# Optimization experiments

Measured on AMD Instinct MI355X. Metric: run time of the kernel, lower is better.

Reference implementation:

```python
"""Hybrid decoder block: parallel head groups (stick-breaking attention heads + multi-scale
causal pooling channel groups) sharing one combined input projection and one output
projection, followed by a dense SwiGLU FFN. Both sub-layers use sandwich RMSNorm and
adaLN shift/scale/gate conditioning from a per-sequence vector c.

Inputs:  x (BATCH, SEQ, D_MODEL), c (BATCH, D_MODEL), per-layer weights stacked on a DEPTH axis.
Output:  (BATCH, SEQ, D_MODEL)
"""
import math
import jax, jax.numpy as jnp
from jax import lax

D_MODEL = 1024
BATCH = 16
SEQ = 2048
DEPTH = 1

MIX_WIDTH = D_MODEL
SB_WIDTH = D_MODEL // 2
SB_HEADS = 8
SB_HEAD_DIM = SB_WIDTH // SB_HEADS
POOL_WIDTH = MIX_WIDTH - SB_WIDTH
POOL_WINDOWS = (2, 4, 8, 16)
POOL_GROUPS = len(POOL_WINDOWS)
POOL_GROUP_DIM = POOL_WIDTH // POOL_GROUPS
IN_WIDTH = 3 * SB_WIDTH + POOL_WIDTH
D_FF = -(-8 * D_MODEL // (3 * 256)) * 256
Q_BLOCK = 128
N_MOD = 6
EPS = 1e-6


def rmsnorm(x, g):
    xf = x.astype(jnp.float32)
    y = xf * lax.rsqrt(jnp.mean(xf * xf, axis=-1, keepdims=True) + EPS)
    return (y * g.astype(jnp.float32)).astype(x.dtype)


def stick_breaking_attention(q, k, v):
    """q, k, v: (B, H, S, dh). Strictly causal stick-breaking attention, 128-query blocks.
    logA[t,s] = logsigmoid(z_ts) + sum_{s<j<t} logsigmoid(-z_tj), z = q.k / sqrt(dh)."""
    S = q.shape[2]
    inv_sqrt = 1.0 / math.sqrt(q.shape[-1])
    outs = []
    for i in range(S // Q_BLOCK):
        L = (i + 1) * Q_BLOCK
        qb = q[:, :, i * Q_BLOCK:L].astype(jnp.float32)
        kb = k[:, :, :L].astype(jnp.float32)
        vb = v[:, :, :L].astype(jnp.float32)
        z = jnp.einsum('bhqd,bhkd->bhqk', qb, kb) * inv_sqrt
        t_idx = i * Q_BLOCK + jnp.arange(Q_BLOCK)[:, None]
        s_idx = jnp.arange(L)[None, :]
        mask = s_idx < t_idx
        log1m = jnp.where(mask, -jax.nn.softplus(z), 0.0)
        after = lax.cumsum(log1m, axis=3, reverse=True) - log1m
        logw = jax.nn.log_sigmoid(z) + after
        w = jnp.where(mask, jnp.exp(jnp.where(mask, logw, 0.0)), 0.0)
        outs.append(jnp.einsum('bhqk,bhkd->bhqd', w, vb))
    return jnp.concatenate(outs, axis=2).astype(v.dtype)


def pooling_mixer(u, w_pool, pool_scale):
    """u: (B, S, POOL_WIDTH). Group g takes the trailing mean over POOL_WINDOWS[g]
    positions (cumulative-sum form, shorter window at the start) minus the token itself,
    then a per-group linear map and a per-channel scale."""
    B, S, P = u.shape
    uf = u.astype(jnp.float32)
    cs = jnp.concatenate([jnp.zeros((B, 1, P), jnp.float32), jnp.cumsum(uf, axis=1)], axis=1)
    t = jnp.arange(S)
    parts = []
    for g, win in enumerate(POOL_WINDOWS):
        sl = slice(g * POOL_GROUP_DIM, (g + 1) * POOL_GROUP_DIM)
        lo = jnp.maximum(t + 1 - win, 0)
        cnt = (t + 1 - lo).astype(jnp.float32)
        csg = cs[..., sl]
        mean = (csg[:, 1:] - csg[:, lo]) / cnt[None, :, None]
        parts.append(mean - uf[..., sl])
    pooled = jnp.stack(parts, axis=2)
    y = jnp.einsum('bsgc,gcd->bsgd', pooled, w_pool.astype(jnp.float32)).reshape(B, S, P)
    return (y * pool_scale.astype(jnp.float32)).astype(u.dtype)


def setup_inputs(seed: int = 0) -> dict:
    key = jax.random.key(seed)
    ks = jax.random.split(key, 16)
    f32 = jnp.float32

    def nrm(k, shape, fan_in):
        return jax.random.normal(k, shape, f32) * fan_in ** -0.5

    def gain(k):
        return 1.0 + 0.05 * jax.random.normal(k, (DEPTH, D_MODEL), f32)

    return {
        "x": jax.random.normal(ks[0], (BATCH, SEQ, D_MODEL), f32),
        "c": jax.random.normal(ks[1], (BATCH, D_MODEL), f32),
        "w_cond": nrm(ks[2], (DEPTH, D_MODEL, N_MOD * D_MODEL), D_MODEL),
        "b_cond": 0.01 * jax.random.normal(ks[3], (DEPTH, N_MOD * D_MODEL), f32),
        "g_mix_pre": gain(ks[4]),
        "g_mix_post": gain(ks[5]),
        "w_in": nrm(ks[6], (DEPTH, D_MODEL, IN_WIDTH), D_MODEL),
        "w_pool": nrm(ks[7], (DEPTH, POOL_GROUPS, POOL_GROUP_DIM, POOL_GROUP_DIM), POOL_GROUP_DIM),
        "pool_scale": 1.0 + 0.1 * jax.random.normal(ks[8], (DEPTH, POOL_WIDTH), f32),
        "w_out": nrm(ks[9], (DEPTH, MIX_WIDTH, D_MODEL), MIX_WIDTH),
        "g_ffn_pre": gain(ks[10]),
        "g_ffn_post": gain(ks[11]),
        "w_gate": nrm(ks[12], (DEPTH, D_MODEL, D_FF), D_MODEL),
        "w_up": nrm(ks[13], (DEPTH, D_MODEL, D_FF), D_MODEL),
        "w_down": nrm(ks[14], (DEPTH, D_FF, D_MODEL), D_FF),
    }


def reference(x, c, w_cond, b_cond, g_mix_pre, g_mix_post, w_in, w_pool, pool_scale,
              w_out, g_ffn_pre, g_ffn_post, w_gate, w_up, w_down):
    B, S, D = x.shape
    for l in range(DEPTH):
        mod = jax.nn.silu(c) @ w_cond[l] + b_cond[l]
        shift_m, scale_m, gate_m, shift_f, scale_f, gate_f = [
            m[:, None, :] for m in jnp.split(mod, N_MOD, axis=-1)]

        h = rmsnorm(x, g_mix_pre[l]) * (1.0 + scale_m) + shift_m
        proj = h @ w_in[l]
        q, k, v, u = jnp.split(proj, [SB_WIDTH, 2 * SB_WIDTH, 3 * SB_WIDTH], axis=-1)
        to_heads = lambda a: a.reshape(B, S, SB_HEADS, SB_HEAD_DIM).transpose(0, 2, 1, 3)
        attn = stick_breaking_attention(to_heads(q), to_heads(k), to_heads(v))
        attn = attn.transpose(0, 2, 1, 3).reshape(B, S, SB_WIDTH)
        pool = pooling_mixer(u, w_pool[l], pool_scale[l])
        mix = jnp.concatenate([attn, pool], axis=-1) @ w_out[l]
        x = x + gate_m * rmsnorm(mix, g_mix_post[l])

        h = rmsnorm(x, g_ffn_pre[l]) * (1.0 + scale_f) + shift_f
        f = (jax.nn.silu(h @ w_gate[l]) * (h @ w_up[l])) @ w_down[l]
        x = x + gate_f * rmsnorm(f, g_ffn_post[l])
    return x
```

## Files before the change

### kernel.hip

```cpp
#include <hip/hip_runtime.h>
#include <hip/hip_cooperative_groups.h>
#include <cstdio>
#include <cstdint>
namespace cg = cooperative_groups;
namespace pg8 {
#define PG8_LAS __attribute__((address_space(3)))
typedef unsigned short bf16_t;
typedef short bf16x8 __attribute__((ext_vector_type(8)));
typedef float f32x4 __attribute__((ext_vector_type(4)));
typedef unsigned u32x4 __attribute__((ext_vector_type(4)));
constexpr int BM = 256, BK = 64, HALF = 128, HTB = HALF * BK * 2  , STAGE_BYTES = 8 * HTB, NXCD = 8, WGM = 8;

__host__ __device__ __forceinline__ int lds_byte(int r, int c) { const int st = (r >> 4) * 2 + (c >> 5), rr = r & 15, cc = c & 31, ob = rr * 64 + cc * 2; return st * 1024 + (ob ^ (((ob >> 9) & 1) << 5)); }
__host__ __device__ __forceinline__ void stage_rc(int b, int& R, int& C) { const int st = b / 1024, sb = b % 1024, swz = sb ^ (((sb >> 9) & 1) << 5); R = (st >> 1) * 16 + swz / 64; C = (st & 1) * 32 + (swz % 64) / 2; }
__host__ __device__ __forceinline__ int perm32(int rho) { const int n = rho >> 4, i = rho & 15; return 8 * (i >> 2) + 4 * n + (i & 3); }

struct Unit { int pm, pn; };
struct Gemm { const bf16_t* A; const bf16_t* Bt; int M, N, K; };

struct StaticOrder {
    int nM, nN, nwg, G, c;
    __host__ __device__ void init(int M, int N, int G_, int c_) { nM = M / BM; nN = N / BM; nwg = nM * nN; G = G_; c = c_; }
    __host__ __device__ bool next(int i, Unit& u) const {
        const long L = (long)i * G + c; if (L >= nwg) return false;
// ... 169 lines not shown
            PG8_WAIT_V(8); PG8_WAIT_L(0); PG8_BAR; PG8_MMA(0, 0, At, B0); PG8_MMA(0, 1, At, B1); PG8_BAR; PG8_SCHED;
            PG8_LDA(At, 1, 1); PG8_STAGE(PG8_SB(1, 0), b3, voffB); PG8_STAGE(PG8_SB(1, 1), b3 + hstep, voffB); PG8_STAGE(PG8_SA(1, 0), a3, voffA);
            PG8_WAIT_V(8); PG8_WAIT_L(0); PG8_BAR; PG8_MMA(1, 0, At, B0); PG8_MMA(1, 1, At, B1); PG8_BAR; PG8_SCHED;
            } else {
            PG8_LDB(B0, 0, 0); PG8_SCHED; PG8_LDA(At, 0, 0); PG8_STAGE(PG8_SA(1, 1), a1 + hstep, voffA);
            PG8_WAIT_L(8); PG8_BAR; PG8_WAIT_L(0); PG8_MMA(0, 0, At, B0); PG8_BAR; PG8_SCHED;
            PG8_LDB(B1, 0, 1); PG8_STAGE(PG8_SB(0, 0), b2, voffB);
            PG8_BAR; PG8_WAIT_L(0); PG8_MMA(0, 1, At, B1); PG8_BAR;
            PG8_LDA(At, 0, 1); PG8_STAGE(PG8_SA(0, 0), a2, voffA);
            PG8_BAR; PG8_WAIT_L(0); PG8_MMA(1, 0, At, B0); PG8_BAR; PG8_SCHED;
            PG8_STAGE(PG8_SB(0, 1), b2 + hstep, voffB);
            PG8_WAIT_V(6); PG8_BAR; PG8_MMA(1, 1, At, B1); PG8_BAR;
            PG8_LDB(B0, 1, 0); PG8_SCHED; PG8_LDA(At, 1, 0); PG8_STAGE(PG8_SA(0, 1), a2 + hstep, voffA);
            PG8_WAIT_L(8); PG8_BAR; PG8_WAIT_L(0); PG8_MMA(0, 0, At, B0); PG8_BAR; PG8_SCHED;
            PG8_LDB(B1, 1, 1); PG8_STAGE(PG8_SB(1, 0), b3, voffB);
            PG8_BAR; PG8_WAIT_L(0); PG8_MMA(0, 1, At, B1); PG8_BAR;
            PG8_LDA(At, 1, 1); PG8_STAGE(PG8_SA(1, 0), a3, voffA);
            PG8_BAR; PG8_WAIT_L(0); PG8_MMA(1, 0, At, B0); PG8_BAR; PG8_SCHED;
            PG8_STAGE(PG8_SB(1, 1), b3 + hstep, voffB);
            PG8_WAIT_V(6); PG8_BAR; PG8_MMA(1, 1, At, B1); PG8_BAR;
            }
        }
        if constexpr (ALIGN_EPI) { if (wr == 0) PG8_BAR; }
        if constexpr (!Epi::AFTER_DRAIN) { E(acc, cur, wr, wc, fr, fq); S.done(cur); }
        if (!has_next) break;
#pragma unroll
        for (int a = 0; a < 2; ++a)
#pragma unroll
            for (int b = 0; b < 2; ++b)
#pragma unroll
                for (int m = 0; m < 4; ++m)
#pragma unroll
                    for (int n = 0; n < 2; ++n) acc[a][b][m][n] = (f32x4){0.f, 0.f, 0.f, 0.f};
        cur = nxt; cA = nA; cB = nB; ++ui;
        if constexpr (ALIGN_EPI) { if (wr == 1) PG8_BAR; }
    }
    PG8_WAIT_V(0);
    if constexpr (!ALIGN_EPI) { if (wr == 0) PG8_BAR; }
    PG8_BAR;
    if constexpr (Epi::AFTER_DRAIN) { E.fused(acc, cur, wr, wc, fr, fq, lds, wid, lane); S.done(cur); }
#undef PG8_SA
#undef PG8_SB
#undef PG8_STAGE
#undef PG8_LDA
#undef PG8_LDB
#undef PG8_MMA
#undef PG8_WAIT_V
#undef PG8_WAIT_L
#undef PG8_BAR
#undef PG8_SCHED
}
}

#ifndef PG8_SP2
#define PG8_SP2 true
#endif
#ifndef PG8_ALIGN
#define PG8_ALIGN true
#endif

constexpr int BATCH = 16, SEQ = 2048, D = 1024, M = BATCH * SEQ;
constexpr int NH = 8, HD = 64, SBW = 512, PW = 512, DFF = 2816, NMOD = 6;
constexpr int PROJ_LD = 1536;
constexpr float EPS = 1e-6f;
constexpr float C2 = 0.125f * 1.4426950408889634f;
constexpr int NWAVES = 8;
#ifndef DUP
#define DUP 0
#endif
constexpr size_t MiB = 1u << 20;
constexpr size_t WS_MOD = 0;
constexpr size_t WS_CTL = 512 * 1024, CTL_BYTES = 16384;
constexpr size_t WS_WIN = 1 * MiB;
constexpr size_t WS_WO = 5 * MiB;
constexpr size_t WS_WGU = 7 * MiB;
constexpr size_t WS_WD = 18 * MiB;
constexpr size_t WS_H = 24 * MiB;
constexpr size_t WS_MIX = 88 * MiB;
constexpr size_t WS_PROJ = 152 * MiB;
constexpr size_t WS_VT = 248 * MiB;
constexpr size_t WS_CAT = 280 * MiB;
constexpr size_t WS_ACT = 152 * MiB;
constexpr size_t WS_X1 = 344 * MiB;
constexpr size_t WS_END = 408 * MiB;
static_assert(WS_ACT + (size_t)M * DFF * 2 <= WS_END, "ws map");
constexpr int LDS_BYTES = 147456;

#define GAS __attribute__((address_space(1)))
#define LAS __attribute__((address_space(3)))
typedef unsigned short bf16;
typedef unsigned v4u __attribute__((ext_vector_type(4)));
typedef unsigned v2u __attribute__((ext_vector_type(2)));
typedef float f32x4 __attribute__((ext_vector_type(4)));
typedef float f32x16 __attribute__((ext_vector_type(16)));
typedef short bf16x8 __attribute__((ext_vector_type(8)));
typedef float f32x2_t __attribute__((ext_vector_type(2))); typedef __bf16 bf16x2_t __attribute__((ext_vector_type(2)));
__device__ __forceinline__ unsigned pk2(float lo, float hi) { f32x2_t v = {lo, hi}; bf16x2_t b = __builtin_convertvector(v, bf16x2_t); return __builtin_bit_cast(unsigned, b); }
__device__ __forceinline__ float bf_lo(unsigned w) { return __uint_as_float(w << 16); }
__device__ __forceinline__ float bf_hi(unsigned w) { return __uint_as_float(w & 0xffff0000u); }
__device__ __forceinline__ float wave_sum(float v) {
#pragma unroll
    for (int o = 1; o < 64; o <<= 1) v += __shfl_xor(v, o);
    return v;
}

struct Params {
    const float *x, *c, *w_cond, *b_cond, *g_mix_pre, *g_mix_post, *w_in, *w_pool, *pool_scale, *w_out, *g_ffn_pre, *g_ffn_post, *w_gate, *w_up, *w_down;
    float* out; unsigned char* ws; int use_cg_sync; int pad;
};

__device__ __forceinline__ void transpose_item(const float* W, int ldw, bf16* WT, int ldt, int k0, int n0, int drow0, LAS float* scr, int lane) {
#pragma unroll
    for (int i = 0; i < 32; ++i) { const int kk = 2 * i + (lane >> 5); scr[kk * 33 + (lane & 31)] = W[(size_t)(k0 + kk) * ldw + n0 + (lane & 31)]; }
    asm volatile("s_waitcnt lgkmcnt(0)" ::: "memory");
    const int c = lane & 7;
#pragma unroll
    for (int j = 0; j < 4; ++j) { const int n = (lane >> 3) + 8 * j; const LAS float* s = scr + (8 * c) * 33 + n;
        v4u o; o.x = pk2(s[0 * 33], s[1 * 33]); o.y = pk2(s[2 * 33], s[3 * 33]); o.z = pk2(s[4 * 33], s[5 * 33]); o.w = pk2(s[6 * 33], s[7 * 33]);
        *(v4u*)(WT + (size_t)(drow0 + n) * ldt + k0 + 8 * c) = o; }
    asm volatile("s_waitcnt lgkmcnt(0)" ::: "memory");
}

__device__ __forceinline__ void p0_prologue(const Params& P, LAS unsigned char* lds, int tid, int lane, int wave, int mode = 3) {
    LAS float* sc = (LAS float*)lds;
    LAS float* red = (LAS float*)(lds + 65536);
    float* mod = (float*)(P.ws + WS_MOD);
    for (int i = tid; i < BATCH * D; i += NWAVES * 64) { const int b = i >> 10, k = i & 1023; const float v = P.c[i]; sc[k * 16 + b] = v / (1.0f + __expf(-v)); }
    __syncthreads();
    if (mode & 1) for (int cgp = blockIdx.x; cgp < (NMOD * D) / 24; cgp += gridDim.x) {
        const int col0 = 24 * cgp;
        if (tid < 504) {
            const int ci = tid % 24, kg = tid / 24;
            float acc[16];
#pragma unroll
            for (int b = 0; b < 16; ++b) acc[b] = 0.f;
            const float* wp = P.w_cond + col0 + ci;
#pragma unroll 16
            for (int k = kg; k < D; k += 21) {
                const float w = wp[(size_t)k * (NMOD * D)];
                const LAS f32x4* s4 = (const LAS f32x4*)(sc + k * 16);
#pragma unroll
                for (int q = 0; q < 4; ++q) { const f32x4 s = s4[q]; acc[4 * q + 0] += s[0] * w; acc[4 * q + 1] += s[1] * w; acc[4 * q + 2] += s[2] * w; acc[4 * q + 3] += s[3] * w; }
            }
#pragma unroll
            for (int b = 0; b < 16; ++b) red[(kg * 24 + ci) * 16 + b] = acc[b];
        }
        __syncthreads();
        if (tid < 384) { const int ci = tid >> 4, b = tid & 15; float s = 0.f;
#pragma unroll
            for (int kg = 0; kg < 21; ++kg) s += red[(kg * 24 + ci) * 16 + b];
            mod[b * (NMOD * D) + col0 + ci] = s + P.b_cond[col0 + ci]; }
        __syncthreads();
    }
    LAS float* scr = (LAS float*)(lds + wave * 16384);
    const int gw = blockIdx.x * NWAVES + wave, NGW = gridDim.x * NWAVES;
    bf16* WinT = (bf16*)(P.ws + WS_WIN); bf16* WoT = (bf16*)(P.ws + WS_WO); bf16* WguT = (bf16*)(P.ws + WS_WGU); bf16* WdT = (bf16*)(P.ws + WS_WD);
    constexpr int I_IN = 16 * 64, I_O = 8 * 32, I_G = 16 * 88, I_D = 44 * 32, I_E = 16 * 64;
    constexpr int NITEMS = I_IN + I_O + 2 * I_G + I_D + I_E;
    if (mode & 2) for (int it = gw; it < NITEMS; it += NGW) {
        int r = it;
        if (r < I_IN) { const int kb = r >> 6, nb = r & 63, n0 = nb * 32; const int sec = n0 >> 9;
            const int drow = (sec == 2) ? 1536 + (n0 - 1024) : (sec == 3) ? 1024 + (n0 - 1536) : n0;
            transpose_item(P.w_in, 2048, WinT, 1024, kb * 64, n0, drow, scr, lane); continue; } r -= I_IN;
        if (r < I_O) { const int kb = r >> 5, nb = r & 31; transpose_item(P.w_out, 1024, WoT, 1024, kb * 64, nb * 32, nb * 32, scr, lane); continue; } r -= I_O;
        if (r < I_G) { const int kb = r / 88, nb = r % 88, n0 = nb * 32; transpose_item(P.w_gate, DFF, WguT, 1024, kb * 64, n0, (n0 >> 7) * 256 + (n0 & 127), scr, lane); continue; } r -= I_G;
        if (r < I_G) { const int kb = r / 88, nb = r % 88, n0 = nb * 32; transpose_item(P.w_up, DFF, WguT, 1024, kb * 64, n0, (n0 >> 7) * 256 + 128 + (n0 & 127), scr, lane); continue; } r -= I_G;
        if (r < I_D) { const int kb = r >> 5, nb = r & 31; transpose_item(P.w_down, 1024, WdT, DFF, kb * 64, nb * 32, nb * 32, scr, lane); continue; } r -= I_D;
        {
            const int nb = r & 15, kc = r >> 4, g = kc >> 4, kl0 = (kc & 15) * 8, n = nb * 64 + lane;
            float acc[8];
#pragma unroll
            for (int i = 0; i < 8; ++i) acc[i] = 0.f;
            const float* wpp = P.w_pool + (size_t)g * 128 * 128 + (size_t)kl0 * 128;
            const float* wop = P.w_out + (size_t)(512 + g * 128) * 1024 + n;
            const float* psp = P.pool_scale + g * 128;
#pragma unroll 16
            for (int c = 0; c < 128; ++c) { const float wo = wop[(size_t)c * 1024] * psp[c];
#pragma unroll
                for (int i = 0; i < 8; ++i) acc[i] += wpp[i * 128 + c] * wo; }
            v4u o; o.x = pk2(acc[0], acc[1]); o.y = pk2(acc[2], acc[3]); o.z = pk2(acc[4], acc[5]); o.w = pk2(acc[6], acc[7]);
            *(v4u*)(WoT + (size_t)n * 1024 + 512 + g * 128 + kl0) = o;
        }
    }
}

__device__ __forceinline__ f32x4 unpack_bf4(v2u w) { return (f32x4){bf_lo(w.x), bf_hi(w.x), bf_lo(w.y), bf_hi(w.y)}; }
__device__ __forceinline__ float sumsq4(const f32x4 (&v)[4]) { float ss = 0.f;
#pragma unroll
    for (int j = 0; j < 4; ++j) ss += (v[j][0] * v[j][0] + v[j][1] * v[j][1]) + (v[j][2] * v[j][2] + v[j][3] * v[j][3]);
    return ss; }
constexpr int NPF = 3;
__device__ __forceinline__ void p1_rows(const Params& P, int lane, int wave) {
    const int gw = blockIdx.x * NWAVES + wave, NGW = gridDim.x * NWAVES;
    const float* mod = (const float*)(P.ws + WS_MOD); bf16* H = (bf16*)(P.ws + WS_H);
    for (int ch = gw; ch < M / 16; ch += NGW) {
        const int r0 = ch * 16, b = r0 / SEQ; const float* mb = mod + (size_t)b * (NMOD * D);
        const f32x4* xb = (const f32x4*)(P.x + (size_t)r0 * D) + lane;
        f32x4 ring[NPF + 1][4];
#pragma unroll
        for (int r = 0; r < NPF; ++r)
#pragma unroll
            for (int j = 0; j < 4; ++j) ring[r][j] = xb[(size_t)r * (D / 4) + 64 * j];
        f32x4 a[4], sh[4];
#pragma unroll
        for (int j = 0; j < 4; ++j) { const int c0 = 4 * lane + 256 * j; const f32x4 g = *(const f32x4*)(P.g_mix_pre + c0), scl = *(const f32x4*)(mb + D + c0); a[j] = g * (scl + 1.0f); sh[j] = *(const f32x4*)(mb + c0); }
#pragma unroll 1
        for (int rb = 0; rb < 16; rb += NPF + 1)
#pragma unroll
        for (int rk = 0; rk < NPF + 1; ++rk) { const int r = rb + rk;
            if (r + NPF < 16) {
#pragma unroll
                for (int j = 0; j < 4; ++j) ring[(rk + NPF) % (NPF + 1)][j] = xb[(size_t)(r + NPF) * (D / 4) + 64 * j]; }
            const f32x4 (&v)[4] = ring[rk];
            const float rstd = 1.0f / sqrtf(wave_sum(sumsq4(v)) * (1.0f / D) + EPS);
            v2u* o8 = (v2u*)(H + (size_t)(r0 + r) * D) + lane;
#pragma unroll
            for (int j = 0; j < 4; ++j) { const f32x4 y = v[j] * rstd * a[j] + sh[j]; v2u w; w.x = pk2(y[0], y[1]); w.y = pk2(y[2], y[3]); o8[64 * j] = w; }
        }
    }
}
__device__ __forceinline__ void p5_rows(const Params& P, int lane, int wave) {
    const int gw = blockIdx.x * NWAVES + wave, NGW = gridDim.x * NWAVES;
    const float* mod = (const float*)(P.ws + WS_MOD); bf16* H = (bf16*)(P.ws + WS_H); const bf16* MIX = (const bf16*)(P.ws + WS_MIX);
    for (int ch = gw; ch < M / 16; ch += NGW) {
        const int r0 = ch * 16, b = r0 / SEQ; const float* mb = mod + (size_t)b * (NMOD * D);
        const f32x4* xb = (const f32x4*)(P.x + (size_t)r0 * D) + lane; const v2u* mbp = (const v2u*)(MIX + (size_t)r0 * D) + lane;
        f32x4 rx[NPF + 1][4]; v2u rm[NPF + 1][4];
#pragma unroll
        for (int r = 0; r < NPF; ++r)
#pragma unroll
            for (int j = 0; j < 4; ++j) { rm[r][j] = mbp[(size_t)r * (D / 4) + 64 * j]; rx[r][j] = xb[(size_t)r * (D / 4) + 64 * j]; }
        f32x4 gm[4], a[4], sh[4];
#pragma unroll
        for (int j = 0; j < 4; ++j) { const int c0 = 4 * lane + 256 * j;
            gm[j] = *(const f32x4*)(mb + 2 * D + c0) * *(const f32x4*)(P.g_mix_post + c0);
            a[j] = *(const f32x4*)(P.g_ffn_pre + c0) * (*(const f32x4*)(mb + 4 * D + c0) + 1.0f); sh[j] = *(const f32x4*)(mb + 3 * D + c0); }
#pragma unroll 1
        for (int rb = 0; rb < 16; rb += NPF + 1)
#pragma unroll
        for (int rk = 0; rk < NPF + 1; ++rk) { const int r = rb + rk;
            if (r + NPF < 16) {
#pragma unroll
                for (int j = 0; j < 4; ++j) { rm[(rk + NPF) % (NPF + 1)][j] = mbp[(size_t)(r + NPF) * (D / 4) + 64 * j]; rx[(rk + NPF) % (NPF + 1)][j] = xb[(size_t)(r + NPF) * (D / 4) + 64 * j]; } }
            const size_t row = (size_t)(r0 + r);
            f32x4 mv[4], xv[4];
#pragma unroll
            for (int j = 0; j < 4; ++j) { mv[j] = unpack_bf4(rm[rk][j]); xv[j] = rx[rk][j]; }
            const float rstd = 1.0f / sqrtf(wave_sum(sumsq4(mv)) * (1.0f / D) + EPS);
#pragma unroll
            for (int j = 0; j < 4; ++j) xv[j] = xv[j] + gm[j] * (mv[j] * rstd);
            const float rstd2 = 1.0f / sqrtf(wave_sum(sumsq4(xv)) * (1.0f / D) + EPS);
            v2u* x8 = (v2u*)((bf16*)(P.ws + WS_X1) + row * D) + lane; v2u* o8 = (v2u*)(H + row * D) + lane;
#pragma unroll
            for (int j = 0; j < 4; ++j) { v2u xw; xw.x = pk2(xv[j][0], xv[j][1]); xw.y = pk2(xv[j][2], xv[j][3]); x8[64 * j] = xw;
                const f32x4 y = xv[j] * rstd2 * a[j] + sh[j]; v2u w; w.x = pk2(y[0], y[1]); w.y = pk2(y[2], y[3]); o8[64 * j] = w; }
        }
    }
}
__device__ __forceinline__ void p8_rows(const Params& P, int lane, int wave) {
    const int gw = blockIdx.x * NWAVES + wave, NGW = gridDim.x * NWAVES;
    const float* mod = (const float*)(P.ws + WS_MOD); const bf16* FB = (const bf16*)(P.ws + WS_MIX); const bf16* X1 = (const bf16*)(P.ws + WS_X1);
    for (int ch = gw; ch < M / 16; ch += NGW) {
        const int r0 = ch * 16, b = r0 / SEQ; const float* mb = mod + (size_t)b * (NMOD * D);
        f32x4* ob = (f32x4*)(P.out + (size_t)r0 * D) + lane; const v2u* fbp = (const v2u*)(FB + (size_t)r0 * D) + lane; const v2u* xbp = (const v2u*)(X1 + (size_t)r0 * D) + lane;
        v2u rx[NPF + 1][4], rf[NPF + 1][4];
#pragma unroll
        for (int r = 0; r < NPF; ++r)
#pragma unroll
            for (int j = 0; j < 4; ++j) { rf[r][j] = fbp[(size_t)r * (D / 4) + 64 * j]; rx[r][j] = xbp[(size_t)r * (D / 4) + 64 * j]; }
        f32x4 gf[4];
#pragma unroll
        for (int j = 0; j < 4; ++j) { const int c0 = 4 * lane + 256 * j; gf[j] = *(const f32x4*)(mb + 5 * D + c0) * *(const f32x4*)(P.g_ffn_post + c0); }
#pragma unroll 1
        for (int rb = 0; rb < 16; rb += NPF + 1)
#pragma unroll
        for (int rk = 0; rk < NPF + 1; ++rk) { const int r = rb + rk;
            if (r + NPF < 16) {
#pragma unroll
                for (int j = 0; j < 4; ++j) { rf[(rk + NPF) % (NPF + 1)][j] = fbp[(size_t)(r + NPF) * (D / 4) + 64 * j]; rx[(rk + NPF) % (NPF + 1)][j] = xbp[(size_t)(r + NPF) * (D / 4) + 64 * j]; } }
            f32x4 fv[4];
#pragma unroll
            for (int j = 0; j < 4; ++j) fv[j] = unpack_bf4(rf[rk][j]);
            const float rstd = 1.0f / sqrtf(wave_sum(sumsq4(fv)) * (1.0f / D) + EPS);
#pragma unroll
            for (int j = 0; j < 4; ++j) ob[(size_t)r * (D / 4) + 64 * j] = unpack_bf4(rx[rk][j]) + gf[j] * (fv[j] * rstd);
        }
    }
}

template <int VAR> __device__ __forceinline__ void attn_unit(const bf16* PROJ, const bf16* VT, bf16* CAT, int b, int h, int qb, int lane) {
    const int r32 = lane & 31, hi = lane >> 5, t0 = qb * 32;
    const bf16* Qp = PROJ + ((size_t)(b * NH + h) * 64 + qb) * 2048 + lane * 8;
    bf16x8 qf[4];
#pragma unroll
    for (int d0 = 0; d0 < 4; ++d0) qf[d0] = *(const bf16x8*)(Qp + d0 * 512);
    const bf16* Kp = PROJ + (size_t)M * SBW + (size_t)(b * NH + h) * (SEQ * HD) + lane * 8;
    const bf16* Vp = VT + (size_t)(b * NH + h) * (SEQ * HD) + lane * 8;
    f32x16 o0 = {}, o1 = {};
    float carry = 1.0f;
    bf16x8 ka[4], va[4], kb[4], vb[4], kc[4], vc[4];
#define LOADK(KF, jt) do { const int jt_ = (jt) > 0 ? (jt) : 0; const bf16* kp_ = Kp + jt_ * 2048; \
        _Pragma("unroll") for (int d0 = 0; d0 < 4; ++d0) KF[d0] = *(const bf16x8*)(kp_ + d0 * 512); } while (0)
#define LOADV(VF, jt) do { const int jt_ = (jt) > 0 ? (jt) : 0; const bf16* vp_ = Vp + jt_ * 2048; \
        VF[0] = *(const bf16x8*)(vp_); VF[1] = *(const bf16x8*)(vp_ + 512); VF[2] = *(const bf16x8*)(vp_ + 1024); VF[3] = *(const bf16x8*)(vp_ + 1536); } while (0)
#define TILE(KF, VF, jt, DIAG) do { \
        f32x16 s = {}; \
        _Pragma("unroll") for (int d0 = 0; d0 < 4; ++d0) s = __builtin_amdgcn_mfma_f32_32x32x16_bf16(KF[d0], qf[d0], s, 0, 0, 0); \
        LOADK(KF, (jt) - 3); \
        float p[16]; \
        _Pragma("unroll") for (int r = 0; r < 16; ++r) p[r] = __builtin_amdgcn_rcpf(1.0f + __builtin_amdgcn_exp2f(s[r]));     \
        if (DIAG) {                                                            \
            _Pragma("unroll") for (int r = 0; r < 16; ++r) { const int kk = 8 * hi + (r & 7) + 16 * (r >> 3); if (kk >= r32) p[r] = 1.0f; } } \
        const float G0 = ((p[0] * p[1]) * (p[2] * p[3])) * ((p[4] * p[5]) * (p[6] * p[7])); \
        const float G1 = ((p[8] * p[9]) * (p[10] * p[11])) * ((p[12] * p[13]) * (p[14] * p[15])); \
        const auto x0 = __builtin_amdgcn_permlane32_swap(__float_as_uint(G0), __float_as_uint(G0), false, false);     \
        const auto x1 = __builtin_amdgcn_permlane32_swap(__float_as_uint(G1), __float_as_uint(G1), false, false); \
        const float T0 = __uint_as_float(x0[0]) * __uint_as_float(x0[1]), T1 = __uint_as_float(x1[0]) * __uint_as_float(x1[1]); \
        float a1 = carry * (hi ? 1.0f : __uint_as_float(x1[1]));               \
        float a0 = carry * T1 * (hi ? 1.0f : __uint_as_float(x0[1]));          \
        float w[16]; \
        _Pragma("unroll") for (int r = 15; r >= 8; --r) { w[r] = (1.0f - p[r]) * a1; a1 *= p[r]; } \
        _Pragma("unroll") for (int r = 7; r >= 0; --r) { w[r] = (1.0f - p[r]) * a0; a0 *= p[r]; } \
        carry *= T0 * T1; \
        v4u pa0, pa1; \
        pa0.x = pk2(w[0], w[1]); pa0.y = pk2(w[2], w[3]); pa0.z = pk2(w[4], w[5]); pa0.w = pk2(w[6], w[7]); \
        pa1.x = pk2(w[8], w[9]); pa1.y = pk2(w[10], w[11]); pa1.z = pk2(w[12], w[13]); pa1.w = pk2(w[14], w[15]); \
        const bf16x8 P0 = __builtin_bit_cast(bf16x8, pa0), P1 = __builtin_bit_cast(bf16x8, pa1); \
        o0 = __builtin_amdgcn_mfma_f32_32x32x16_bf16(VF[0], P0, o0, 0, 0, 0); \
        o1 = __builtin_amdgcn_mfma_f32_32x32x16_bf16(VF[2], P0, o1, 0, 0, 0); \
        o0 = __builtin_amdgcn_mfma_f32_32x32x16_bf16(VF[1], P1, o0, 0, 0, 0); \
        o1 = __builtin_amdgcn_mfma_f32_32x32x16_bf16(VF[3], P1, o1, 0, 0, 0); \
        LOADV(VF, (jt) - 3); \
    } while (0)
#define DONE(jt) ((jt) == 0 || __ballot(carry >= 1.17549435e-38f) == 0ull)
    LOADK(ka, qb); LOADV(va, qb); LOADK(kb, qb - 1); LOADV(vb, qb - 1); LOADK(kc, qb - 2); LOADV(vc, qb - 2);
    TILE(ka, va, qb, true);
    if (!DONE(qb)) {
        int j = qb - 1;
        for (;;) {
            TILE(kb, vb, j, false); if (DONE(j)) break; --j;
            TILE(kc, vc, j, false); if (DONE(j)) break; --j;
            TILE(ka, va, j, false); if (DONE(j)) break; --j;
        }
    }
#undef LOADK
#undef LOADV
#undef TILE
#undef DONE
    bf16* Op = CAT + (size_t)(b * SEQ + t0 + r32) * D + h * HD + 4 * hi;
#pragma unroll
    for (int g = 0; g < 4; ++g) {
        v2u w0, w1; w0.x = pk2(o0[4 * g], o0[4 * g + 1]); w0.y = pk2(o0[4 * g + 2], o0[4 * g + 3]); w1.x = pk2(o1[4 * g], o1[4 * g + 1]); w1.y = pk2(o1[4 * g + 2], o1[4 * g + 3]);
        *(v2u*)(Op + 8 * g) = w0; *(v2u*)(Op + 32 + 8 * g) = w1; }
}
__device__ __forceinline__ void p3_mixers(const Params& P, int tid, int lane, int wave, int mode = 3) {
    const bf16* PROJ = (const bf16*)(P.ws + WS_PROJ); const bf16* VT = (const bf16*)(P.ws + WS_VT); bf16* CAT = (bf16*)(P.ws + WS_CAT);
    const int gw = blockIdx.x * NWAVES + wave, NGW = gridDim.x * NWAVES;
    constexpr int NQB = SEQ / 32, NUNITS = BATCH * NH * NQB;
    if (mode & 1) for (int u = gw; u < NUNITS; u += NGW) { const int qb = u % NQB, bh = u / NQB;
        if (mode & 16) attn_unit<0>(PROJ, VT, (bf16*)(P.ws + WS_END), bh / NH, bh % NH, qb, lane);
        else attn_unit<0>(PROJ, VT, CAT, bh / NH, bh % NH, qb, lane); }
    if (mode & 2) for (int wi = gw; wi < M / 16; wi += NGW) {
        const int m0 = wi * 16, sq0 = m0 & (SEQ - 1), g = lane >> 4, win = 2 << g;
        const bf16* up = PROJ + (size_t)2 * M * SBW + (size_t)m0 * PW + lane * 8;
        float acc[8];
#pragma unroll
        for (int i = 0; i < 8; ++i) acc[i] = 0.f;
#pragma unroll
        for (int i = 1; i < 16; ++i) { const bool valid = (i < win) && (sq0 - i >= 0); const v4u w = *(const v4u*)(up - (ptrdiff_t)(valid ? i : 0) * PW); const float f = valid ? 1.0f : 0.0f;
            acc[0] += f * bf_lo(w.x); acc[1] += f * bf_hi(w.x); acc[2] += f * bf_lo(w.y); acc[3] += f * bf_hi(w.y); acc[4] += f * bf_lo(w.z); acc[5] += f * bf_hi(w.z); acc[6] += f * bf_lo(w.w); acc[7] += f * bf_hi(w.w); }
#pragma unroll 4
        for (int r = 0; r < 16; ++r) {
            const int sq = sq0 + r, ob = sq - (win - 1); const bool valid = ob >= 0;
            const v4u cur = *(const v4u*)(up + (size_t)r * PW);
            const v4u old = *(const v4u*)(up + (ptrdiff_t)(valid ? r - (win - 1) : r) * PW); const float f = valid ? 1.0f : 0.0f;
            const float c0 = bf_lo(cur.x), c1 = bf_hi(cur.x), c2 = bf_lo(cur.y), c3 = bf_hi(cur.y), c4 = bf_lo(cur.z), c5 = bf_hi(cur.z), c6 = bf_lo(cur.w), c7 = bf_hi(cur.w);
            acc[0] += c0; acc[1] += c1; acc[2] += c2; acc[3] += c3; acc[4] += c4; acc[5] += c5; acc[6] += c6; acc[7] += c7;
            const float inv = 1.0f / (float)((sq + 1 < win) ? sq + 1 : win);
            v4u o; o.x = pk2(acc[0] * inv - c0, acc[1] * inv - c1); o.y = pk2(acc[2] * inv - c2, acc[3] * inv - c3); o.z = pk2(acc[4] * inv - c4, acc[5] * inv - c5); o.w = pk2(acc[6] * inv - c6, acc[7] * inv - c7);
            *(v4u*)(CAT + (size_t)(m0 + r) * D + SBW + lane * 8) = o;
            acc[0] -= f * bf_lo(old.x); acc[1] -= f * bf_hi(old.x); acc[2] -= f * bf_lo(old.y); acc[3] -= f * bf_hi(old.y); acc[4] -= f * bf_lo(old.z); acc[5] -= f * bf_hi(old.z); acc[6] -= f * bf_lo(old.w); acc[7] -= f * bf_hi(old.w);
        }
    }
}

typedef GAS unsigned gu32;
#define XB_TMO      128
#define XB_XCNT(j)  (256  + 64 * (j))
#define XB_XSUB(j)  (1280 + 64 * (j))
#define XB_XGEN(j)  (2304 + 64 * (j))
#define XB_TOP      3328
#define XB_TOPGEN   3392
#define XCD_BAR_WORDS 3456
#define XB_SPIN_CAP (1u << 18)

__device__ __forceinline__ unsigned xb_ld(unsigned* p)              { return __hip_atomic_load(p, __ATOMIC_RELAXED, __HIP_MEMORY_SCOPE_AGENT); }
__device__ __forceinline__ unsigned xb_add(unsigned* p, unsigned v) { return __hip_atomic_fetch_add(p, v, __ATOMIC_RELAXED, __HIP_MEMORY_SCOPE_AGENT); }
__device__ __forceinline__ unsigned xb_xcc_id() { return (unsigned)__builtin_amdgcn_s_getreg((3 << 11) | 20) & 0xFu; }
#define XB_SPIN(cond, bar) do { unsigned _sp = 0; while (cond) { __builtin_amdgcn_s_sleep(1); \
    if ((++_sp & 255u) == 0u) { if (xb_ld(&(bar)[XB_TMO])) break; if (_sp > XB_SPIN_CAP) { atomicAdd(&(bar)[XB_TMO], 1u); break; } } } } while (0)

struct XcdBarrier {
    unsigned* bar; unsigned x;
    volatile LAS unsigned* st;
};

__device__ __forceinline__ XcdBarrier xcd_barrier_post(unsigned* bar, volatile LAS unsigned* st) {
    XcdBarrier b; b.bar = bar; b.x = xb_xcc_id(); b.st = st;
    if (threadIdx.x == 0) (void)xb_add(&bar[XB_XCNT(b.x)], 1u);
    return b;
}
__device__ __forceinline__ void xcd_barrier_complete(unsigned* bar, unsigned x, unsigned& nloc, unsigned& nx) {
    const unsigned G = gridDim.x * gridDim.y * gridDim.z;
    unsigned sum, cnt, mine, sp = 0u;
    for (;;) {
        sum = 0u; cnt = 0u; mine = 0u;
#pragma unroll
        for (unsigned j = 0; j < 16; ++j) { const unsigned c = xb_ld(&bar[XB_XCNT(j)]); sum += c; cnt += (c > 0u) ? 1u : 0u; mine = (j == x) ? c : mine; }
        if (sum == G) break;
        __builtin_amdgcn_s_sleep(1);
        if ((++sp & 255u) == 0u) { if (xb_ld(&bar[XB_TMO])) break; if (sp > XB_SPIN_CAP) { atomicAdd(&bar[XB_TMO], 1u); break; } }
    }
    nloc = mine > 0u ? mine : 1u; nx = cnt > 0u ? cnt : 1u;
}

__device__ __forceinline__ void xcd_barrier(const XcdBarrier& b) {
    asm volatile("s_waitcnt vmcnt(0)" ::: "memory");
    __syncthreads();
    if (threadIdx.x == 0) {
        unsigned* bar = b.bar;
        __builtin_amdgcn_s_waitcnt(0);
        unsigned nloc = b.st[0], nx = b.st[1];
        if (nloc == 0u) { xcd_barrier_complete(bar, b.x, nloc, nx); b.st[0] = nloc; b.st[1] = nx; }
        const unsigned old = xb_add(&bar[XB_XSUB(b.x)], 1u);
        const unsigned gen = old / nloc;
        if (old + 1u == (gen + 1u) * nloc) {
            __builtin_amdgcn_fence(__ATOMIC_RELEASE, "agent");
            asm volatile("s_waitcnt vmcnt(0)" ::: "memory");
            const unsigned og = xb_add(&bar[XB_TOP], 1u);
            const unsigned tg = og / nx;
            if (og + 1u == (tg + 1u) * nx) xb_add(&bar[XB_TOPGEN], 1u);
            else XB_SPIN(xb_ld(&bar[XB_TOPGEN]) == tg, bar);
            __builtin_amdgcn_fence(__ATOMIC_ACQUIRE, "agent");
            xb_add(&bar[XB_XGEN(b.x)], 1u);
            asm volatile("s_waitcnt vmcnt(0)" ::: "memory");
        } else {
            XB_SPIN(xb_ld(&bar[XB_XGEN(b.x)]) == gen, bar);
            __builtin_amdgcn_fence(__ATOMIC_ACQUIRE, "agent");
            asm volatile("s_waitcnt vmcnt(0)" ::: "memory");
        }
    }
    __syncthreads();
}

__global__ void __launch_bounds__(NWAVES * 64, 2) hybrid_fwd(Params P) {
    extern __shared__ __attribute__((aligned(16))) unsigned char lds_raw[];
    cg::grid_group grid = cg::this_grid();
    LAS unsigned char* lds = (LAS unsigned char*)lds_raw;
    const int tid = threadIdx.x, lane = tid & 63, wave = __builtin_amdgcn_readfirstlane(tid >> 6);
    const int G = gridDim.x, bx = blockIdx.x;
    bf16* WinT = (bf16*)(P.ws + WS_WIN); bf16* WoT = (bf16*)(P.ws + WS_WO); bf16* WguT = (bf16*)(P.ws + WS_WGU); bf16* WdT = (bf16*)(P.ws + WS_WD);
    bf16* H = (bf16*)(P.ws + WS_H); bf16* MIX = (bf16*)(P.ws + WS_MIX); bf16* PROJ = (bf16*)(P.ws + WS_PROJ); bf16* VT = (bf16*)(P.ws + WS_VT); bf16* CAT = (bf16*)(P.ws + WS_CAT); bf16* ACT = (bf16*)(P.ws + WS_ACT);

    volatile LAS unsigned* bst = (volatile LAS unsigned*)(lds + 131072 + 512);
    if (tid < 2) bst[tid] = 0u;
    __syncthreads();
    const XcdBarrier bar = xcd_barrier_post((unsigned*)(P.ws + WS_CTL), bst);
    if (P.use_cg_sync) grid.sync();
#define GRID_BAR() xcd_barrier(bar)
    p0_prologue(P, lds, tid, lane, wave);
    if (DUP == 1) { __syncthreads(); p0_prologue(P, lds, tid, lane, wave); }
    if (DUP == 11) { __syncthreads(); p0_prologue(P, lds, tid, lane, wave, 1); }
    if (DUP == 12) { __syncthreads(); p0_prologue(P, lds, tid, lane, wave, 2); }
    GRID_BAR();
    p1_rows(P, lane, wave);
    if (DUP == 2) p1_rows(P, lane, wave);
    GRID_BAR();
    {
        { pg8::Gemm g{H, WinT, M, PROJ_LD, D}; pg8::StaticOrder S; S.init(M, PROJ_LD, G, bx);
          pg8::EpiQKU E{PROJ, PROJ + (size_t)M * SBW, PROJ + (size_t)2 * M * SBW, C2};
          pg8::gemm_phase<pg8::EpiQKU, pg8::StaticOrder, PG8_ALIGN, PG8_SP2>(lds, g, S, E); }
        { pg8::Gemm g{WinT + (size_t)PROJ_LD * D, H, SBW, M, D}; pg8::StaticOrder S; S.init(SBW, M, G, bx);
          pg8::EpiVT E{VT};
          pg8::gemm_phase<pg8::EpiVT, pg8::StaticOrder, PG8_ALIGN, PG8_SP2>(lds, g, S, E); }
        if (DUP == 20) { pg8::Gemm g{H, WinT, M, PROJ_LD, D}; pg8::StaticOrder S; S.init(M, PROJ_LD, G, bx);
          pg8::EpiQKU E{PROJ, PROJ + (size_t)M * SBW, PROJ + (size_t)2 * M * SBW, C2};
          pg8::gemm_phase<pg8::EpiQKU, pg8::StaticOrder, PG8_ALIGN, PG8_SP2>(lds, g, S, E); }
        if (DUP == 21) { pg8::Gemm g{WinT + (size_t)PROJ_LD * D, H, SBW, M, D}; pg8::StaticOrder S; S.init(SBW, M, G, bx);
          pg8::EpiVT E{VT};
          pg8::gemm_phase<pg8::EpiVT, pg8::StaticOrder, PG8_ALIGN, PG8_SP2>(lds, g, S, E); }
    }
    GRID_BAR();
    p3_mixers(P, tid, lane, wave);
    if (DUP == 3) p3_mixers(P, tid, lane, wave, 3 + 4);
    if (DUP == 31) p3_mixers(P, tid, lane, wave, 1 + 4);
    if (DUP == 33) p3_mixers(P, tid, lane, wave, 1 + 8);
    if (DUP == 34) p3_mixers(P, tid, lane, wave, 1 + 16);
    if (DUP == 32) p3_mixers(P, tid, lane, wave, 2);
    GRID_BAR();
    {
        pg8::Gemm g{CAT, WoT, M, D, D}; pg8::StaticOrder S; S.init(M, D, G, bx);
        pg8::EpiBf16<0> E{MIX, D, nullptr, 0, 0, 1.f};
        pg8::gemm_phase<pg8::EpiBf16<0>, pg8::StaticOrder, PG8_ALIGN, PG8_SP2>(lds, g, S, E);
        if (DUP == 4) pg8::gemm_phase<pg8::EpiBf16<0>, pg8::StaticOrder, PG8_ALIGN, PG8_SP2>(lds, g, S, E);
    }
    GRID_BAR();
    p5_rows(P, lane, wave);
    if (DUP == 5) p5_rows(P, lane, wave);
    GRID_BAR();
    {
        pg8::Gemm g{H, WguT, M, 2 * DFF, D}; pg8::StaticOrder S; S.init(M, 2 * DFF, G, bx);
        pg8::EpiSwiGLU E{ACT, DFF};
        pg8::gemm_phase<pg8::EpiSwiGLU, pg8::StaticOrder, PG8_ALIGN, PG8_SP2>(lds, g, S, E);
        if (DUP == 6) pg8::gemm_phase<pg8::EpiSwiGLU, pg8::StaticOrder, PG8_ALIGN, PG8_SP2>(lds, g, S, E);
    }
    GRID_BAR();
    {
        pg8::Gemm g{ACT, WdT, M, D, DFF}; pg8::StaticOrder S; S.init(M, D, G, bx);
        pg8::EpiBf16<0> E{MIX, D, nullptr, 0, 0, 1.f};
        pg8::gemm_phase<pg8::EpiBf16<0>, pg8::StaticOrder, PG8_ALIGN, PG8_SP2>(lds, g, S, E);
        if (DUP == 7) pg8::gemm_phase<pg8::EpiBf16<0>, pg8::StaticOrder, PG8_ALIGN, PG8_SP2>(lds, g, S, E);
    }
    GRID_BAR();
    if (DUP == 9) { for (int i = 0; i < 16; ++i) GRID_BAR(); }
    p8_rows(P, lane, wave);
}

extern "C" void kernel_launch(void* const* d_in, const int* in_sizes, int n_in, void* d_out, int out_size, void* d_ws, size_t ws_size, hipStream_t stream) {
    static int grid = 0;
    if (grid == 0) {
        if (n_in != 15 || in_sizes[0] != M * D || out_size != M * D || ws_size < WS_END) { fprintf(stderr, "kernel_launch: unexpected shapes (n_in %d, in0 %d, out %d, ws %zu); nothing launched\n", n_in, n_in > 0 ? in_sizes[0] : -1, out_size, ws_size); grid = -1; return; }
        int dev = 0, cus = 0, per_cu = 0;
        if (hipGetDevice(&dev) != hipSuccess || hipDeviceGetAttribute(&cus, hipDeviceAttributeMultiprocessorCount, dev) != hipSuccess) { grid = -1; return; }
        if (hipFuncSetAttribute((const void*)hybrid_fwd, hipFuncAttributeMaxDynamicSharedMemorySize, LDS_BYTES) != hipSuccess) { fprintf(stderr, "kernel_launch: hipFuncSetAttribute failed\n"); grid = -1; return; }
        if (hipOccupancyMaxActiveBlocksPerMultiprocessor(&per_cu, (const void*)hybrid_fwd, NWAVES * 64, LDS_BYTES) != hipSuccess || per_cu < 1) { fprintf(stderr, "kernel_launch: occupancy query says %d blocks per CU\n", per_cu); per_cu = 1; }
        (void)hipGetLastError();
        grid = cus * per_cu;
    }
    if (grid < 0) return;
    if (hipMemsetAsync((char*)d_ws + WS_CTL, 0, CTL_BYTES, stream) != hipSuccess) { fprintf(stderr, "kernel_launch: memset of the barrier words failed\n"); return; }
    Params p{};
    p.x = (const float*)d_in[0]; p.c = (const float*)d_in[1]; p.w_cond = (const float*)d_in[2]; p.b_cond = (const float*)d_in[3]; p.g_mix_pre = (const float*)d_in[4]; p.g_mix_post = (const float*)d_in[5];
    p.w_in = (const float*)d_in[6]; p.w_pool = (const float*)d_in[7]; p.pool_scale = (const float*)d_in[8]; p.w_out = (const float*)d_in[9]; p.g_ffn_pre = (const float*)d_in[10]; p.g_ffn_post = (const float*)d_in[11];
    p.w_gate = (const float*)d_in[12]; p.w_up = (const float*)d_in[13]; p.w_down = (const float*)d_in[14];
    p.out = (float*)d_out; p.ws = (unsigned char*)d_ws;
    void* args[] = {&p};
    const hipError_t e = hipLaunchCooperativeKernel((const void*)hybrid_fwd, dim3(grid), dim3(NWAVES * 64), args, LDS_BYTES, stream);
    if (e != hipSuccess) fprintf(stderr, "kernel_launch: cooperative launch failed: %s (grid %d)\n", hipGetErrorString(e), grid);
}
```

Baseline: 947.9 us.

## Split cond GEMM into K-partials, reformulate stick-breaking weights, add dynamic attention scheduling

The conditioning matvec is now split into 16 K-chunks times 16 column chunks that write partial sums to workspace. Each row worker reduces those partials itself in p1_rows, with the shift and scale terms staged in LDS. The stick-breaking weights are now built from exp(z)/(1+exp(z)) running products with one reciprocal per half-tile, replacing a sigmoid reciprocal per element, and the early-exit test becomes an overflow threshold on the product. Attention units are pulled from a per-workgroup LDS atomic counter so waves balance the uneven causal work. The risks are redundant partial reduction in every row chunk, overflow clamping at 120, and changed rounding.

```diff
diff --git a/kernel.hip b/kernel.hip
--- a/kernel.hip
+++ b/kernel.hip
@@ -275,7 +275,9 @@
 constexpr size_t WS_CAT = 280 * MiB;
 constexpr size_t WS_ACT = 152 * MiB;
 constexpr size_t WS_X1 = 344 * MiB;
-constexpr size_t WS_END = 408 * MiB;
+constexpr size_t WS_XB = 408 * MiB;
+constexpr size_t WS_PART = 409 * MiB;
+constexpr size_t WS_END = 416 * MiB;
 static_assert(WS_ACT + (size_t)M * DFF * 2 <= WS_END, "ws map");
 constexpr int LDS_BYTES = 147456;
 
@@ -316,33 +318,33 @@
 
 __device__ __forceinline__ void p0_prologue(const Params& P, LAS unsigned char* lds, int tid, int lane, int wave, int mode = 3) {
     LAS float* sc = (LAS float*)lds;
-    LAS float* red = (LAS float*)(lds + 65536);
-    float* mod = (float*)(P.ws + WS_MOD);
-    for (int i = tid; i < BATCH * D; i += NWAVES * 64) { const int b = i >> 10, k = i & 1023; const float v = P.c[i]; sc[k * 16 + b] = v / (1.0f + __expf(-v)); }
-    __syncthreads();
-    if (mode & 1) for (int cgp = blockIdx.x; cgp < (NMOD * D) / 24; cgp += gridDim.x) {
-        const int col0 = 24 * cgp;
-        if (tid < 504) {
-            const int ci = tid % 24, kg = tid / 24;
-            float acc[16];
-#pragma unroll
-            for (int b = 0; b < 16; ++b) acc[b] = 0.f;
-            const float* wp = P.w_cond + col0 + ci;
-#pragma unroll 16
-            for (int k = kg; k < D; k += 21) {
-                const float w = wp[(size_t)k * (NMOD * D)];
-                const LAS f32x4* s4 = (const LAS f32x4*)(sc + k * 16);
-#pragma unroll
-                for (int q = 0; q < 4; ++q) { const f32x4 s = s4[q]; acc[4 * q + 0] += s[0] * w; acc[4 * q + 1] += s[1] * w; acc[4 * q + 2] += s[2] * w; acc[4 * q + 3] += s[3] * w; }
-            }
-#pragma unroll
-            for (int b = 0; b < 16; ++b) red[(kg * 24 + ci) * 16 + b] = acc[b];
-        }
+    LAS float* red = (LAS float*)(lds + 4096);
+    float* part = (float*)(P.ws + WS_PART);
+    if (mode & 1) for (int item = blockIdx.x; item < 256; item += gridDim.x) {
+        const int kc = item >> 4, cc = item & 15;
+        for (int i = tid; i < 1024; i += NWAVES * 64) { const int b = i >> 6, kk = i & 63; const float v = P.c[b * D + 64 * kc + kk]; sc[kk * 16 + b] = v / (1.0f + __expf(-v)); }
         __syncthreads();
-        if (tid < 384) { const int ci = tid >> 4, b = tid & 15; float s = 0.f;
-#pragma unroll
-            for (int kg = 0; kg < 21; ++kg) s += red[(kg * 24 + ci) * 16 + b];
-            mod[b * (NMOD * D) + col0 + ci] = s + P.b_cond[col0 + ci]; }
+        if (tid < 480) {
+            const int cg4 = tid % 96, ks = tid / 96;
+            f32x4 acc[16];
+#pragma unroll
+            for (int b = 0; b < 16; ++b) acc[b] = (f32x4){0.f, 0.f, 0.f, 0.f};
+            const float* wp = P.w_cond + (size_t)(64 * kc + ks) * (NMOD * D) + 384 * cc + 4 * cg4;
+            f32x4 wv[13];
+#pragma unroll
+            for (int i = 0; i < 13; ++i) wv[i] = (ks + 5 * i < 64) ? *(const f32x4*)(wp + (size_t)(5 * i) * (NMOD * D)) : (f32x4){0.f, 0.f, 0.f, 0.f};
+#pragma unroll
+            for (int i = 0; i < 13; ++i) { const int kk = (ks + 5 * i < 64) ? ks + 5 * i : 63; const LAS f32x4* s4 = (const LAS f32x4*)(sc + kk * 16);
+#pragma unroll
+                for (int q = 0; q < 4; ++q) { const f32x4 s = s4[q]; acc[4 * q + 0] += wv[i] * s[0]; acc[4 * q + 1] += wv[i] * s[1]; acc[4 * q + 2] += wv[i] * s[2]; acc[4 * q + 3] += wv[i] * s[3]; } }
+#pragma unroll
+            for (int b = 0; b < 16; ++b) *(LAS f32x4*)(red + (ks * 16 + b) * 384 + 4 * cg4) = acc[b];
+        }
+        __syncthreads();
+        for (int idx = tid; idx < 16 * 384; idx += NWAVES * 64) { const int b = idx / 384, col = idx % 384; float s = 0.f;
+#pragma unroll
+            for (int ks = 0; ks < 5; ++ks) s += red[(ks * 16 + b) * 384 + col];
+            part[((size_t)kc * 16 + b) * (NMOD * D) + 384 * cc + col] = s; }
         __syncthreads();
     }
     LAS float* scr = (LAS float*)(lds + wave * 16384);
@@ -383,11 +385,27 @@
     for (int j = 0; j < 4; ++j) ss += (v[j][0] * v[j][0] + v[j][1] * v[j][1]) + (v[j][2] * v[j][2] + v[j][3] * v[j][3]);
     return ss; }
 constexpr int NPF = 3;
-__device__ __forceinline__ void p1_rows(const Params& P, int lane, int wave) {
+__device__ __forceinline__ void p1_rows(const Params& P, LAS unsigned char* lds, int tid, int lane, int wave) {
     const int gw = blockIdx.x * NWAVES + wave, NGW = gridDim.x * NWAVES;
-    const float* mod = (const float*)(P.ws + WS_MOD); bf16* H = (bf16*)(P.ws + WS_H);
+    float* mod = (float*)(P.ws + WS_MOD); bf16* H = (bf16*)(P.ws + WS_H); const float* part = (const float*)(P.ws + WS_PART);
+    LAS float* ms = (LAS float*)lds;
     for (int ch = gw; ch < M / 16; ch += NGW) {
-        const int r0 = ch * 16, b = r0 / SEQ; const float* mb = mod + (size_t)b * (NMOD * D);
+        const int r0 = ch * 16, b = r0 / SEQ;
+        {
+            const int sub = ((ch - wave) / NWAVES) & 15;
+            float sv[5]; int cols[5];
+#pragma unroll
+            for (int j = 0; j < 5; ++j) { cols[j] = j < 4 ? tid + 512 * j : 2048 + 256 * sub + (tid & 255); sv[j] = P.b_cond[cols[j]]; }
+#pragma unroll 4
+            for (int kc = 0; kc < 16; ++kc) { const float* pp = part + ((size_t)kc * 16 + b) * (NMOD * D);
+#pragma unroll
+                for (int j = 0; j < 5; ++j) sv[j] += pp[cols[j]]; }
+            __syncthreads();
+#pragma unroll
+            for (int j = 0; j < 4; ++j) ms[cols[j]] = sv[j];
+            if (tid < 256) mod[(size_t)b * (NMOD * D) + cols[4]] = sv[4];
+            __syncthreads();
+        }
         const f32x4* xb = (const f32x4*)(P.x + (size_t)r0 * D) + lane;
         f32x4 ring[NPF + 1][4];
 #pragma unroll
@@ -396,7 +414,7 @@
             for (int j = 0; j < 4; ++j) ring[r][j] = xb[(size_t)r * (D / 4) + 64 * j];
         f32x4 a[4], sh[4];
 #pragma unroll
-        for (int j = 0; j < 4; ++j) { const int c0 = 4 * lane + 256 * j; const f32x4 g = *(const f32x4*)(P.g_mix_pre + c0), scl = *(const f32x4*)(mb + D + c0); a[j] = g * (scl + 1.0f); sh[j] = *(const f32x4*)(mb + c0); }
+        for (int j = 0; j < 4; ++j) { const int c0 = 4 * lane + 256 * j; const f32x4 g = *(const f32x4*)(P.g_mix_pre + c0), scl = *(const LAS f32x4*)(ms + D + c0); a[j] = g * (scl + 1.0f); sh[j] = *(const LAS f32x4*)(ms + c0); }
 #pragma unroll 1
         for (int rb = 0; rb < 16; rb += NPF + 1)
 #pragma unroll
@@ -490,7 +508,7 @@
     const bf16* Kp = PROJ + (size_t)M * SBW + (size_t)(b * NH + h) * (SEQ * HD) + lane * 8;
     const bf16* Vp = VT + (size_t)(b * NH + h) * (SEQ * HD) + lane * 8;
     f32x16 o0 = {}, o1 = {};
-    float carry = 1.0f;
+    float qc = 1.0f;
     bf16x8 ka[4], va[4], kb[4], vb[4], kc[4], vc[4];
 #define LOADK(KF, jt) do { const int jt_ = (jt) > 0 ? (jt) : 0; const bf16* kp_ = Kp + jt_ * 2048; \
         _Pragma("unroll") for (int d0 = 0; d0 < 4; ++d0) KF[d0] = *(const bf16x8*)(kp_ + d0 * 512); } while (0)
@@ -500,21 +518,21 @@
         f32x16 s = {}; \
         _Pragma("unroll") for (int d0 = 0; d0 < 4; ++d0) s = __builtin_amdgcn_mfma_f32_32x32x16_bf16(KF[d0], qf[d0], s, 0, 0, 0); \
         LOADK(KF, (jt) - 3); \
-        float p[16]; \
-        _Pragma("unroll") for (int r = 0; r < 16; ++r) p[r] = __builtin_amdgcn_rcpf(1.0f + __builtin_amdgcn_exp2f(s[r]));     \
+        float e[16], dd[16]; \
+        _Pragma("unroll") for (int r = 0; r < 16; ++r) { e[r] = __builtin_amdgcn_exp2f(__builtin_fminf(s[r], 120.0f)); dd[r] = 1.0f + e[r]; }     \
         if (DIAG) {                                                            \
-            _Pragma("unroll") for (int r = 0; r < 16; ++r) { const int kk = 8 * hi + (r & 7) + 16 * (r >> 3); if (kk >= r32) p[r] = 1.0f; } } \
-        const float G0 = ((p[0] * p[1]) * (p[2] * p[3])) * ((p[4] * p[5]) * (p[6] * p[7])); \
-        const float G1 = ((p[8] * p[9]) * (p[10] * p[11])) * ((p[12] * p[13]) * (p[14] * p[15])); \
+            _Pragma("unroll") for (int r = 0; r < 16; ++r) { const int kk = 8 * hi + (r & 7) + 16 * (r >> 3); if (kk >= r32) { e[r] = 0.0f; dd[r] = 1.0f; } } } \
+        const float G0 = ((dd[0] * dd[1]) * (dd[2] * dd[3])) * ((dd[4] * dd[5]) * (dd[6] * dd[7])); \
+        const float G1 = ((dd[8] * dd[9]) * (dd[10] * dd[11])) * ((dd[12] * dd[13]) * (dd[14] * dd[15])); \
         const auto x0 = __builtin_amdgcn_permlane32_swap(__float_as_uint(G0), __float_as_uint(G0), false, false);     \
         const auto x1 = __builtin_amdgcn_permlane32_swap(__float_as_uint(G1), __float_as_uint(G1), false, false); \
         const float T0 = __uint_as_float(x0[0]) * __uint_as_float(x0[1]), T1 = __uint_as_float(x1[0]) * __uint_as_float(x1[1]); \
-        float a1 = carry * (hi ? 1.0f : __uint_as_float(x1[1]));               \
-        float a0 = carry * T1 * (hi ? 1.0f : __uint_as_float(x0[1]));          \
+          \
+        float r1 = __builtin_amdgcn_rcpf(qc * (hi ? 1.0f : __uint_as_float(x1[1])) * G1); \
+        float r0 = __builtin_amdgcn_rcpf(qc * T1 * (hi ? 1.0f : __uint_as_float(x0[1])) * G0); \
         float w[16]; \
-        _Pragma("unroll") for (int r = 15; r >= 8; --r) { w[r] = (1.0f - p[r]) * a1; a1 *= p[r]; } \
-        _Pragma("unroll") for (int r = 7; r >= 0; --r) { w[r] = (1.0f - p[r]) * a0; a0 *= p[r]; } \
-        carry *= T0 * T1; \
+        _Pragma("unroll") for (int r = 0; r < 8; ++r) { w[r] = e[r] * r0; r0 *= dd[r]; w[8 + r] = e[8 + r] * r1; r1 *= dd[8 + r]; } \
+        qc *= T0 * T1; \
         v4u pa0, pa1; \
         pa0.x = pk2(w[0], w[1]); pa0.y = pk2(w[2], w[3]); pa0.z = pk2(w[4], w[5]); pa0.w = pk2(w[6], w[7]); \
         pa1.x = pk2(w[8], w[9]); pa1.y = pk2(w[10], w[11]); pa1.z = pk2(w[12], w[13]); pa1.w = pk2(w[14], w[15]); \
@@ -525,7 +543,7 @@
         o1 = __builtin_amdgcn_mfma_f32_32x32x16_bf16(VF[3], P1, o1, 0, 0, 0); \
         LOADV(VF, (jt) - 3); \
     } while (0)
-#define DONE(jt) ((jt) == 0 || __ballot(carry >= 1.17549435e-38f) == 0ull)
+#define DONE(jt) ((jt) == 0 || __ballot(qc <= 8.507059e37f) == 0ull)
     LOADK(ka, qb); LOADV(va, qb); LOADK(kb, qb - 1); LOADV(vb, qb - 1); LOADK(kc, qb - 2); LOADV(vc, qb - 2);
     TILE(ka, va, qb, true);
     if (!DONE(qb)) {
@@ -546,13 +564,22 @@
         v2u w0, w1; w0.x = pk2(o0[4 * g], o0[4 * g + 1]); w0.y = pk2(o0[4 * g + 2], o0[4 * g + 3]); w1.x = pk2(o1[4 * g], o1[4 * g + 1]); w1.y = pk2(o1[4 * g + 2], o1[4 * g + 3]);
         *(v2u*)(Op + 8 * g) = w0; *(v2u*)(Op + 32 + 8 * g) = w1; }
 }
-__device__ __forceinline__ void p3_mixers(const Params& P, int tid, int lane, int wave, int mode = 3) {
+__device__ __forceinline__ void p3_mixers(const Params& P, LAS unsigned char* lds, int tid, int lane, int wave, int mode = 3) {
     const bf16* PROJ = (const bf16*)(P.ws + WS_PROJ); const bf16* VT = (const bf16*)(P.ws + WS_VT); bf16* CAT = (bf16*)(P.ws + WS_CAT);
     const int gw = blockIdx.x * NWAVES + wave, NGW = gridDim.x * NWAVES;
     constexpr int NQB = SEQ / 32, NUNITS = BATCH * NH * NQB;
-    if (mode & 1) for (int u = gw; u < NUNITS; u += NGW) { const int qb = u % NQB, bh = u / NQB;
-        if (mode & 16) attn_unit<0>(PROJ, VT, (bf16*)(P.ws + WS_END), bh / NH, bh % NH, qb, lane);
-        else attn_unit<0>(PROJ, VT, CAT, bh / NH, bh % NH, qb, lane); }
+    if (mode & 1) {
+        LAS unsigned* qctr = (LAS unsigned*)(lds + 131072 + 1024) + ((mode >> 4) & 1);
+        bf16* dst = (mode & 16) ? (bf16*)(P.ws + WS_END) : CAT;
+        const unsigned per_wg = (unsigned)(NUNITS / (int)gridDim.x);
+        for (;;) {
+            unsigned i = 0; if (lane == 0) i = __hip_atomic_fetch_add(qctr, 1u, __ATOMIC_RELAXED, __HIP_MEMORY_SCOPE_WORKGROUP);
+            i = (unsigned)__builtin_amdgcn_readfirstlane((int)i);
+            if (i >= per_wg) break;
+            const int u = (int)(i >> 3) * NGW + (int)blockIdx.x * NWAVES + (int)(i & 7), qb = u % NQB, bh = u / NQB;
+            attn_unit<0>(PROJ, VT, dst, bh / NH, bh % NH, qb, lane);
+        }
+    }
     if (mode & 2) for (int wi = gw; wi < M / 16; wi += NGW) {
         const int m0 = wi * 16, sq0 = m0 & (SEQ - 1), g = lane >> 4, win = 2 << g;
         const bf16* up = PROJ + (size_t)2 * M * SBW + (size_t)m0 * PW + lane * 8;
@@ -657,6 +684,7 @@
 
     volatile LAS unsigned* bst = (volatile LAS unsigned*)(lds + 131072 + 512);
     if (tid < 2) bst[tid] = 0u;
+    if (tid >= 64 && tid < 68) ((volatile LAS unsigned*)(lds + 131072 + 1024))[tid - 64] = 0u;
     __syncthreads();
     const XcdBarrier bar = xcd_barrier_post((unsigned*)(P.ws + WS_CTL), bst);
     if (P.use_cg_sync) grid.sync();
@@ -666,8 +694,8 @@
     if (DUP == 11) { __syncthreads(); p0_prologue(P, lds, tid, lane, wave, 1); }
     if (DUP == 12) { __syncthreads(); p0_prologue(P, lds, tid, lane, wave, 2); }
     GRID_BAR();
-    p1_rows(P, lane, wave);
-    if (DUP == 2) p1_rows(P, lane, wave);
+    p1_rows(P, lds, tid, lane, wave);
+    if (DUP == 2) p1_rows(P, lds, tid, lane, wave);
     GRID_BAR();
     {
         { pg8::Gemm g{H, WinT, M, PROJ_LD, D}; pg8::StaticOrder S; S.init(M, PROJ_LD, G, bx);
@@ -684,12 +712,12 @@
           pg8::gemm_phase<pg8::EpiVT, pg8::StaticOrder, PG8_ALIGN, PG8_SP2>(lds, g, S, E); }
     }
     GRID_BAR();
-    p3_mixers(P, tid, lane, wave);
-    if (DUP == 3) p3_mixers(P, tid, lane, wave, 3 + 4);
-    if (DUP == 31) p3_mixers(P, tid, lane, wave, 1 + 4);
-    if (DUP == 33) p3_mixers(P, tid, lane, wave, 1 + 8);
-    if (DUP == 34) p3_mixers(P, tid, lane, wave, 1 + 16);
-    if (DUP == 32) p3_mixers(P, tid, lane, wave, 2);
+    p3_mixers(P, lds, tid, lane, wave);
+    if (DUP == 3) p3_mixers(P, lds, tid, lane, wave, 3 + 4);
+    if (DUP == 31) p3_mixers(P, lds, tid, lane, wave, 1 + 4);
+    if (DUP == 33) p3_mixers(P, lds, tid, lane, wave, 1 + 8);
+    if (DUP == 34) p3_mixers(P, lds, tid, lane, wave, 1 + 16);
+    if (DUP == 32) p3_mixers(P, lds, tid, lane, wave, 2);
     GRID_BAR();
     {
         pg8::Gemm g{CAT, WoT, M, D, D}; pg8::StaticOrder S; S.init(M, D, G, bx);
```

Result: no change. 932.5 us (-1.6%).
